# Optimization experiments

Measured on AMD Instinct MI355X. Metric: run time of the kernel, lower is better.

## Reference

```python
import jax, jax.numpy as jnp
from jax import lax

D_MODEL = 1024
BATCH = 2
SEQ = 8192
DEPTH = 2
DEC_BATCH = 128
DEC_SEQ = 8
PAST_LEN = 8192

RWKV_HEAD = 64
RWKV_HEADS = D_MODEL // RWKV_HEAD
DECAY_LORA = 64
ICL_LORA = 64
GN_EPS = 64e-5
ATT_HEAD_DIM = 64
ATT_HEADS = D_MODEL // ATT_HEAD_DIM
ATT_KV_HEADS = 4
ATT_GROUP = ATT_HEADS // ATT_KV_HEADS
WINDOW = 128
BLOCK = WINDOW
ATT_SCALE = ATT_HEAD_DIM ** -0.5
NEG = -1e30
N_A = (DEPTH + 1) // 2
N_B = DEPTH // 2
ALPHA = (2 * DEPTH) ** 0.25
BETA = (8 * DEPTH) ** -0.25
LN_EPS = 1e-5


def layer_norm(x, g, b):
    xf = x.astype(jnp.float32)
    mu = jnp.mean(xf, -1, keepdims=True)
    var = jnp.mean(jnp.square(xf - mu), -1, keepdims=True)
    return ((xf - mu) * lax.rsqrt(var + LN_EPS) * g.astype(jnp.float32) + b.astype(jnp.float32)).astype(x.dtype)


def rwkv7_mixer(x, shift_prev, wkv0, mu, w_in, w0, w1, w2, a0, a1, a2, k_k, k_a, r_k, gn_g, gn_b, w_out):
    B, T, D = x.shape
    H, N = RWKV_HEADS, RWKV_HEAD
    f32 = jnp.float32
    x_prev = jnp.concatenate([shift_prev[:, None, :].astype(x.dtype), x[:, :-1]], axis=1)
    xx = x_prev - x
    xs = x[None] + xx[None] * mu[:, None, None, :]
    rkvg = jnp.einsum('pbtd,pde->pbte', xs[:4], w_in)
    r, k, v, g = rkvg[0], rkvg[1], rkvg[2], rkvg[3]
    wl = (w0 + jnp.tanh(xs[4] @ w1) @ w2).astype(f32)
    decay = jnp.exp(-jnp.exp(-jax.nn.softplus(-wl) - 0.5))
    a = jax.nn.sigmoid((a0 + (xs[5] @ a1) @ a2).astype(f32))
    heads = lambda t: t.reshape(B, T, H, N)
    kk = heads(k.astype(f32) * k_k.astype(f32))
    kk = kk / jnp.maximum(jnp.sqrt(jnp.sum(kk * kk, -1, keepdims=True)), 1e-12)
    kf = k.astype(f32) * (1.0 + (a - 1.0) * k_a.astype(f32))
    rh, kh, vh, ah, wh = heads(r.astype(f32)), heads(kf), heads(v.astype(f32)), heads(a), heads(decay)
    seq = (jnp.moveaxis(rh, 1, 0), jnp.moveaxis(wh, 1, 0), jnp.moveaxis(kh, 1, 0),
           jnp.moveaxis(vh, 1, 0), jnp.moveaxis(kk, 1, 0), jnp.moveaxis(kk * ah, 1, 0))

    def step(S, inp):
        r_t, w_t, k_t, v_t, kk_t, b_t = inp
        sa = jnp.einsum('bhvk,bhk->bhv', S, kk_t)
        S = S * w_t[:, :, None, :] - sa[..., None] * b_t[:, :, None, :] + v_t[..., None] * k_t[:, :, None, :]
        return S, jnp.einsum('bhvk,bhk->bhv', S, r_t)

    S_fin, ys = lax.scan(step, wkv0.astype(f32), seq)
    y = jnp.moveaxis(ys, 0, 1)
    m = jnp.mean(y, -1, keepdims=True)
    var = jnp.mean(jnp.square(y - m), -1, keepdims=True)
    y = (y - m) * lax.rsqrt(var + GN_EPS) * gn_g.astype(f32).reshape(H, N) + gn_b.astype(f32).reshape(H, N)
    y = y + jnp.sum(rh * kh * r_k.astype(f32), -1, keepdims=True) * vh
    out = (y.reshape(B, T, D).astype(x.dtype) * jax.nn.silu(g)) @ w_out
    return out, x[:, -1], S_fin.astype(x.dtype)


def swa_project(x, w_in):
    B, T, _ = x.shape
    HQ, HKV = ATT_HEADS * ATT_HEAD_DIM, ATT_KV_HEADS * ATT_HEAD_DIM
    z = x @ w_in
    q = z[..., :HQ].reshape(B, T, ATT_KV_HEADS, ATT_GROUP, ATT_HEAD_DIM)
    k = z[..., HQ:HQ + HKV].reshape(B, T, ATT_KV_HEADS, ATT_HEAD_DIM)
    v = z[..., HQ + HKV:HQ + 2 * HKV].reshape(B, T, ATT_KV_HEADS, ATT_HEAD_DIM)
    gate = z[..., HQ + 2 * HKV:]
    return q, k, v, gate


def alibi_slopes():
    h = jnp.arange(1, ATT_HEADS + 1, dtype=jnp.float32)
    return jnp.exp2(-8.0 * h / ATT_HEADS).reshape(ATT_KV_HEADS, ATT_GROUP)


def window_attend(q, k, v, q_pos, k_pos, sinks):
    s = jnp.einsum('bnqhgd,bnshd->bnhgqs', q, k, preferred_element_type=jnp.float32) * ATT_SCALE
    dist = q_pos[:, :, None] - k_pos[:, None, :]
    live = (dist >= 0) & (dist < WINDOW) & (k_pos[:, None, :] >= 0)
    s = s - alibi_slopes()[None, None, :, :, None, None] * dist.astype(jnp.float32)[None, :, None, None]
    s = jnp.where(live[None, :, None, None], s, NEG)
    sink = jnp.broadcast_to(sinks.astype(jnp.float32).reshape(ATT_KV_HEADS, ATT_GROUP)[None, None, :, :, None, None],
                            s.shape[:-1] + (1,))
    p = jax.nn.softmax(jnp.concatenate([s, sink], -1), axis=-1)[..., :-1]
    return jnp.einsum('bnhgqs,bnshd->bnqhgd', p.astype(v.dtype), v)


def swa_prompt(x, w_in, sinks, w_out):
    B, T, _ = x.shape
    nb = T // BLOCK
    q, k, v, gate = swa_project(x, w_in)
    qb = q.reshape(B, nb, BLOCK, ATT_KV_HEADS, ATT_GROUP, ATT_HEAD_DIM)
    kb = k.reshape(B, nb, BLOCK, ATT_KV_HEADS, ATT_HEAD_DIM)
    vb = v.reshape(B, nb, BLOCK, ATT_KV_HEADS, ATT_HEAD_DIM)
    band = lambda t: jnp.concatenate([jnp.concatenate([jnp.zeros_like(t[:, :1]), t[:, :-1]], 1), t], 2)
    pos = jnp.arange(T, dtype=jnp.int32).reshape(nb, BLOCK)
    k_pos = jnp.concatenate([pos - BLOCK, pos], 1)
    o = window_attend(qb, band(kb), band(vb), pos, k_pos, sinks).reshape(B, T, -1)
    out = (o * jax.nn.silu(gate)) @ w_out
    keep = min(WINDOW, T)
    return out, k[:, T - keep:], v[:, T - keep:]


def swa_sample(x, buf_k, buf_v, w_in, sinks, w_out):
    B, T, _ = x.shape
    wb = buf_k.shape[1]
    q, k, v, gate = swa_project(x, w_in)
    keys = jnp.concatenate([buf_k.astype(k.dtype), k], 1)
    vals = jnp.concatenate([buf_v.astype(v.dtype), v], 1)
    q_pos = PAST_LEN + jnp.arange(T, dtype=jnp.int32)
    k_pos = jnp.concatenate([PAST_LEN - wb + jnp.arange(wb, dtype=jnp.int32), q_pos])
    o = window_attend(q[:, None], keys[:, None], vals[:, None], q_pos[None], k_pos[None], sinks)[:, 0]
    out = (o.reshape(B, T, -1) * jax.nn.silu(gate)) @ w_out
    return out, keys[:, T:], vals[:, T:]


def setup_inputs(seed: int = 0) -> dict:
    key = jax.random.key(seed)
    ks = jax.random.split(key, 26)
    f32 = jnp.float32
    D, H, N = D_MODEL, RWKV_HEADS, RWKV_HEAD
    HQ, HKV = ATT_HEADS * ATT_HEAD_DIM, ATT_KV_HEADS * ATT_HEAD_DIM
    wb = min(WINDOW, PAST_LEN)
    nrm = lambda k, shape, s: s * jax.random.normal(k, shape, f32)
    att_cols = jnp.concatenate([jnp.ones((HQ + HKV,), f32), jnp.full((HKV,), BETA, f32), jnp.ones((HQ,), f32)])
    return {
        'x_prompt': nrm(ks[0], (BATCH, SEQ, D), 1.0),
        'x_sample': nrm(ks[1], (DEC_BATCH, DEC_SEQ, D), 1.0),
        'state_wkv': nrm(ks[2], (N_A, DEC_BATCH, H, N, N), 0.3),
        'state_shift': nrm(ks[3], (N_A, DEC_BATCH, D), 1.0),
        'cache_win_k': nrm(ks[4], (N_B, DEC_BATCH, wb, ATT_KV_HEADS, ATT_HEAD_DIM), 1.0),
        'cache_win_v': nrm(ks[5], (N_B, DEC_BATCH, wb, ATT_KV_HEADS, ATT_HEAD_DIM), 1.0),
        'ln_g': 1.0 + nrm(ks[6], (DEPTH, D), 0.05),
        'ln_b': nrm(ks[7], (DEPTH, D), 0.02),
        'rwkv_mu': jax.random.uniform(ks[8], (N_A, 6, D), f32),
        'rwkv_w_in': nrm(ks[9], (N_A, 4, D, D), D ** -0.5) * jnp.array([1.0, 1.0, BETA, 1.0], f32)[None, :, None, None],
        'rwkv_w0': jax.random.uniform(ks[10], (N_A, D), f32, -6.0, 1.0),
        'rwkv_w1': nrm(ks[11], (N_A, D, DECAY_LORA), D ** -0.5),
        'rwkv_w2': nrm(ks[12], (N_A, DECAY_LORA, D), 0.5 * DECAY_LORA ** -0.5),
        'rwkv_a0': nrm(ks[13], (N_A, D), 0.3),
        'rwkv_a1': nrm(ks[14], (N_A, D, ICL_LORA), D ** -0.5),
        'rwkv_a2': nrm(ks[15], (N_A, ICL_LORA, D), 0.5 * ICL_LORA ** -0.5),
        'rwkv_k_k': 0.85 + nrm(ks[16], (N_A, D), 0.05),
        'rwkv_k_a': 1.0 + nrm(ks[17], (N_A, D), 0.05),
        'rwkv_r_k': nrm(ks[18], (N_A, H, N), 0.1),
        'rwkv_gn_g': 1.0 + nrm(ks[19], (N_A, D), 0.05),
        'rwkv_gn_b': nrm(ks[20], (N_A, D), 0.02),
        'rwkv_w_out': nrm(ks[21], (N_A, D, D), BETA * D ** -0.5),
        'att_w_in': nrm(ks[22], (N_B, D, 2 * HQ + 2 * HKV), D ** -0.5) * att_cols,
        'att_sinks': nrm(ks[23], (N_B, ATT_HEADS), 1.0),
        'att_w_out': nrm(ks[24], (N_B, HQ, D), BETA * HQ ** -0.5),
    }


def reference(x_prompt, x_sample, state_wkv, state_shift, cache_win_k, cache_win_v, ln_g, ln_b,
              rwkv_mu, rwkv_w_in, rwkv_w0, rwkv_w1, rwkv_w2, rwkv_a0, rwkv_a1, rwkv_a2, rwkv_k_k,
              rwkv_k_a, rwkv_r_k, rwkv_gn_g, rwkv_gn_b, rwkv_w_out, att_w_in, att_sinks, att_w_out):
    xp, xs = x_prompt, x_sample
    bp = xp.shape[0]
    wkv_p, sh_p, wk_p, wv_p = [], [], [], []
    wkv_s, sh_s, wk_s, wv_s = [], [], [], []
    for i in range(DEPTH):
        j = i // 2
        if i % 2 == 0:
            prm = (rwkv_mu[j], rwkv_w_in[j], rwkv_w0[j], rwkv_w1[j], rwkv_w2[j], rwkv_a0[j], rwkv_a1[j],
                   rwkv_a2[j], rwkv_k_k[j], rwkv_k_a[j], rwkv_r_k[j], rwkv_gn_g[j], rwkv_gn_b[j], rwkv_w_out[j])
            zero_shift = jnp.zeros((bp, D_MODEL), xp.dtype)
            zero_wkv = jnp.zeros((bp, RWKV_HEADS, RWKV_HEAD, RWKV_HEAD), xp.dtype)
            dp, shp, Sp = rwkv7_mixer(xp, zero_shift, zero_wkv, *prm)
            ds, shs, Ss = rwkv7_mixer(xs, state_shift[j], state_wkv[j], *prm)
            wkv_p.append(Sp); sh_p.append(shp); wkv_s.append(Ss); sh_s.append(shs)
        else:
            dp, kp, vp = swa_prompt(xp, att_w_in[j], att_sinks[j], att_w_out[j])
            ds, ksn, vsn = swa_sample(xs, cache_win_k[j], cache_win_v[j], att_w_in[j], att_sinks[j], att_w_out[j])
            wk_p.append(kp); wv_p.append(vp); wk_s.append(ksn); wv_s.append(vsn)
        xp = layer_norm(ALPHA * xp + dp, ln_g[i], ln_b[i])
        xs = layer_norm(ALPHA * xs + ds, ln_g[i], ln_b[i])
    new_wkv_prompt = jnp.stack(wkv_p)
    new_shift_prompt = jnp.stack(sh_p)
    new_win_k_prompt = jnp.stack(wk_p)
    new_win_v_prompt = jnp.stack(wv_p)
    new_wkv_sample = jnp.stack(wkv_s)
    new_shift_sample = jnp.stack(sh_s)
    new_win_k_sample = jnp.stack(wk_s)
    new_win_v_sample = jnp.stack(wv_s)
    return (xp, xs, new_wkv_prompt, new_shift_prompt, new_win_k_prompt, new_win_v_prompt,
            new_wkv_sample, new_shift_sample, new_win_k_sample, new_win_v_sample)
```

## Files before the change

### kernel.hip

```cpp
#include <hip/hip_runtime.h>
#include <hip/hip_cooperative_groups.h>
#include <stdint.h>
#include <cstdio>
namespace cg = cooperative_groups;

#ifndef PHMASK
#define PHMASK 0xFFF
#endif
#ifndef USE_BIG
#define USE_BIG 1
#endif
#ifndef PROBE
#define PROBE 0
#endif
#ifndef REPMASK
#define REPMASK 0
#endif
#ifndef MULTI_LAUNCH
#define MULTI_LAUNCH 0
#endif

typedef unsigned short bf16_t;
typedef _Float16 f16_t;
typedef __attribute__((ext_vector_type(8))) short bf16x8;
// ... 100 lines not shown
  asm volatile("s_waitcnt vmcnt(0)" ::: "memory");
  __syncthreads();
  if (threadIdx.x == 0) {
    unsigned* bar = b.bar;
    __builtin_amdgcn_s_waitcnt(0);
    unsigned nloc = b.st[0], nx = b.st[1];
    if (nloc == 0u) { xcd_barrier_complete(bar, b.x, nloc, nx); b.st[0] = nloc; b.st[1] = nx; }
    const unsigned old = xb_add(&bar[XB_XSUB(b.x)], 1u);
    const unsigned gen = old / nloc;
    if (old + 1u == (gen + 1u) * nloc) {
      __builtin_amdgcn_fence(__ATOMIC_RELEASE, "agent");
      asm volatile("s_waitcnt vmcnt(0)" ::: "memory");
      const unsigned og = xb_add(&bar[XB_TOP], 1u);
      const unsigned tg = og / nx;
      if (og + 1u == (tg + 1u) * nx) xb_add(&bar[XB_TOPGEN], 1u);
      else XB_SPIN(xb_ld(&bar[XB_TOPGEN]) == tg, bar);
      __builtin_amdgcn_fence(__ATOMIC_ACQUIRE, "agent");
      xb_add(&bar[XB_XGEN(b.x)], 1u);
      asm volatile("s_waitcnt vmcnt(0)" ::: "memory");
    } else {
      XB_SPIN(xb_ld(&bar[XB_XGEN(b.x)]) == gen, bar);
      __builtin_amdgcn_fence(__ATOMIC_ACQUIRE, "agent");
      asm volatile("s_waitcnt vmcnt(0)" ::: "memory");
    }
  }
  __syncthreads();
}

__device__ __forceinline__ unsigned short f2h_bits(float f) { const _Float16 h = (_Float16)f; return __builtin_bit_cast(unsigned short, h); }
__device__ __forceinline__ unsigned pack2h(float a, float b) { return (unsigned)f2h_bits(a) | ((unsigned)f2h_bits(b) << 16); }
__device__ __forceinline__ void transpose_tile(const float* __restrict__ src, int ld, int k0, int n0, bf16_t* __restrict__ dst, int ldd, float* tile, bool half = false) {
  const int t = threadIdx.x;
  {
    const int n = t & 63, kq = t >> 6;
#pragma unroll 4
    for (int i = 0; i < 16; i++) { const int k = i * 4 + kq; tile[k * 65 + n] = src[(size_t)(k0 + k) * ld + n0 + n]; }
  }
  __syncthreads();
  {
    const int k = t & 63, nq = t >> 6;
#pragma unroll 4
    for (int i = 0; i < 16; i++) { const int n2 = i * 4 + nq; const float v_ = tile[k * 65 + n2]; dst[(size_t)(n0 + n2) * ldd + k0 + k] = half ? f2h_bits(v_) : f2bf(v_); }
  }
  __syncthreads();
}

__device__ __forceinline__ void late_weight_prep(const Params& P, unsigned char* smem, int first, int stride) {
  float* tile = (float*)smem;
  for (int id = 1088 + first; id < 2240; id += stride) {
    if (id < 1344) { const int r = id - 1088; transpose_tile(P.w_out, DM, (r >> 4) * 64, (r & 15) * 64, P.WtOut0, DM, tile); }
    else if (id < 1984) { const int r = id - 1344; transpose_tile(P.att_w_in, 2560, (r / 40) * 64, (r % 40) * 64, P.WtIn1, DM, tile); }
    else { const int r = id - 1984; transpose_tile(P.att_w_out, DM, (r >> 4) * 64, (r & 15) * 64, P.WtOut1, DM, tile); }
  }
}
__device__ __forceinline__ void phase_prep(const Params& P, unsigned char* smem, int bid, int nb) {
  float* tile = (float*)smem;
  const int t = threadIdx.x;
  const int NITEMS = 2242 + 4352 + 130;
  for (int id = bid; id < NITEMS; id += nb) {
    if (id < 1024) { const int p = id >> 8, r = id & 255; transpose_tile(P.w_in + (size_t)p * DM * DM, DM, (r >> 4) * 64, (r & 15) * 64, P.WtIn0 + (size_t)p * DM * DM, DM, tile, true); }
    else if (id < 1040) transpose_tile(P.w1, 64, (id - 1024) * 64, 0, P.WtIn0 + (size_t)4096 * DM, DM, tile, true);
    else if (id < 1056) transpose_tile(P.a1, 64, (id - 1040) * 64, 0, P.WtIn0 + (size_t)4224 * DM, DM, tile, true);
    else if (id < 1072) transpose_tile(P.w2, DM, 0, (id - 1056) * 64, P.W2t, 64, tile);
    else if (id < 1088) transpose_tile(P.a2, DM, 0, (id - 1072) * 64, P.A2t, 64, tile);
    else if (id < 2240) { }
    else if (id < 2242) {
      uint4* z = (uint4*)(P.WtIn0 + (size_t)(id == 2240 ? 4160 : 4288) * DM);
      for (int i = t; i < 8192; i += 256) z[i] = make_uint4(0, 0, 0, 0);
      if (id == 2240) for (int i = t; i < 6 * DM; i += 256) P.MU16[i] = f2h_bits(P.mu[i]);
    } else if (id < 2242 + 4352) {
      const int it = id - 2242;
#pragma unroll
      for (int q = 0; q < 4; q++) {
        const int m = it * 4 + q;
        const float4 x = ((const float4*)xin_row(P, m))[t];
        float4 pv = make_float4(0.f, 0.f, 0.f, 0.f);
        if (m < NPR) { if ((m & (TP - 1)) != 0) pv = ((const float4*)xin_row(P, m - 1))[t]; }
        else { const int ms = m - NPR; if ((ms & 7) != 0) pv = ((const float4*)xin_row(P, m - 1))[t]; else pv = ((const float4*)(P.state_shift + (size_t)(ms >> 3) * DM))[t]; }
        uint2 xb, xxb;
        xb.x = pack2h(x.x, x.y); xb.y = pack2h(x.z, x.w);
        xxb.x = pack2h(pv.x - x.x, pv.y - x.y); xxb.y = pack2h(pv.z - x.z, pv.w - x.w);
        ((uint2*)(P.XB + (size_t)m * DM))[t] = xb;
        ((uint2*)(P.XXB + (size_t)m * DM))[t] = xxb;
      }
    } else {
      const int r = id - (2242 + 4352);
      if (r < 2) ((float4*)(P.out + OUT_SH_P + (size_t)r * DM))[t] = ((const float4*)(P.x_prompt + ((size_t)r * TP + TP - 1) * DM))[t];
      else { const int b = r - 2; ((float4*)(P.out + OUT_SH_S + (size_t)b * DM))[t] = ((const float4*)(P.x_sample + ((size_t)b * 8 + 7) * DM))[t]; }
    }
  }
}

#define LDB 48
typedef _Float16 f16x8 __attribute__((ext_vector_type(8)));
typedef _Float16 f16x2 __attribute__((ext_vector_type(2)));
__device__ __forceinline__ unsigned xs16(unsigned x, unsigned d, unsigned m) {
  const f16x2 r = __builtin_elementwise_fma(__builtin_bit_cast(f16x2, d), __builtin_bit_cast(f16x2, m), __builtin_bit_cast(f16x2, x));
  return __builtin_bit_cast(unsigned, r);
}
template <int MODE>
__device__ __forceinline__ void gemm_tile(const Params& P, unsigned char* smem, int mt, int nt) {
  constexpr int KT = (MODE == 2) ? 1 : 16;
  bf16_t* Asb[2]; bf16_t* Bsb[2];
  Asb[0] = (bf16_t*)smem; Bsb[0] = Asb[0] + 128 * LDB; Asb[1] = Bsb[0] + 128 * LDB; Bsb[1] = Asb[1] + 128 * LDB;
  const int t = threadIdx.x, lane = t & 63, w = t >> 6;
  const int wm = w >> 1, wn = w & 1;
  const int g = lane >> 4, lc = lane & 15;
  const int lr = t >> 2, lc4 = t & 3;
  const int m0 = mt * 128, n0 = nt * 128;

  const bf16_t* Ap; const bf16_t* A2p = nullptr; const bf16_t* mup = nullptr; const bf16_t* Bp; int lda, ldb;
  if (MODE == 1) {
    const int p = (nt < 32) ? (nt >> 3) : (4 + (nt - 32));
    Ap = P.XB; A2p = P.XXB; lda = DM; mup = P.MU16 + (size_t)p * DM;
    Bp = P.WtIn0 + (size_t)((nt < 32) ? n0 : (4096 + (nt - 32) * 128)) * DM; ldb = DM;
  } else if (MODE == 2) {
    Ap = (nt < 8) ? P.H1 : P.H2; lda = 64;
    Bp = ((nt < 8) ? P.W2t : P.A2t) + (size_t)((nt & 7) * 128) * 64; ldb = 64;
  } else if (MODE == 3) { Ap = P.Gb; lda = DM; Bp = P.WtOut0 + (size_t)n0 * DM; ldb = DM; }
  else if (MODE == 4 || MODE == 6) { Ap = P.Rb; lda = DM; Bp = P.WtIn1 + (size_t)n0 * DM; ldb = DM; }
  else { Ap = P.Gb; lda = DM; Bp = P.WtOut1 + (size_t)n0 * DM; ldb = DM; }

  f32x4 acc[4][4];
#pragma unroll
  for (int i = 0; i < 4; i++)
#pragma unroll
    for (int j = 0; j < 4; j++) acc[i][j] = (f32x4){0.f, 0.f, 0.f, 0.f};

  u32x4 ra[2][2][2], rb[2][2][2], ra2[2][2][2], rmu[2][2];
  const unsigned voffA = (unsigned)(lr * lda + lc4 * 8) * 2u;
  const unsigned voffB = (unsigned)(lr * ldb + lc4 * 8) * 2u;
  const char* baseA = (const char*)(Ap + (size_t)m0 * lda);
  const char* baseA2 = (const char*)(A2p + (size_t)m0 * lda);
  const char* baseB = (const char*)Bp;
#define LOADH(S_, kt_, H_) do { if ((kt_) < KT) { \
    _Pragma("unroll") for (int ii_ = 0; ii_ < 2; ii_++) { \
      const size_t uo_ = ((size_t)(64 * ii_) * lda + (size_t)(kt_) * 64 + 32 * (H_)) * 2; \
      const size_t uob_ = ((size_t)(64 * ii_) * ldb + (size_t)(kt_) * 64 + 32 * (H_)) * 2; \
      ra[S_][H_][ii_] = *(const u32x4*)(baseA + uo_ + voffA); \
      if (MODE == 1) ra2[S_][H_][ii_] = *(const u32x4*)(baseA2 + uo_ + voffA); \
      rb[S_][H_][ii_] = *(const u32x4*)(baseB + uob_ + voffB); \
    } \
    if (MODE == 1) rmu[S_][H_] = *(const u32x4*)(mup + (kt_) * 64 + 32 * (H_) + lc4 * 8); \
  } } while (0)
#define STOREH(S_, H_, B_) do { \
    _Pragma("unroll") for (int ii_ = 0; ii_ < 2; ii_++) { \
      const int row_ = lr + 64 * ii_; \
      u32x4 av_ = ra[S_][H_][ii_]; \
      if (MODE == 1) { \
        const u32x4 xv_ = ra[S_][H_][ii_], dv_ = ra2[S_][H_][ii_], mv_ = rmu[S_][H_]; \
        av_ = (u32x4){xs16(xv_.x, dv_.x, mv_.x), xs16(xv_.y, dv_.y, mv_.y), xs16(xv_.z, dv_.z, mv_.z), xs16(xv_.w, dv_.w, mv_.w)}; \
      } \
      *(u32x4*)(Asb[B_] + row_ * LDB + lc4 * 8) = av_; \
      *(u32x4*)(Bsb[B_] + row_ * LDB + lc4 * 8) = rb[S_][H_][ii_]; \
    } \
  } while (0)
#define COMPUTE_SUB(B_) do { if (!(MODE == 6 && PROBE == 3)) { \
    bf16x8 af[4], bfr[4]; \
    _Pragma("unroll") for (int i = 0; i < 4; i++) af[i] = *(const bf16x8*)(Bsb[B_] + (wn * 64 + i * 16 + lc) * LDB + g * 8); \
    _Pragma("unroll") for (int j = 0; j < 4; j++) bfr[j] = *(const bf16x8*)(Asb[B_] + (wm * 64 + j * 16 + lc) * LDB + g * 8); \
    _Pragma("unroll") for (int i = 0; i < 4; i++) \
      _Pragma("unroll") for (int j = 0; j < 4; j++) { \
        if (MODE == 1) acc[i][j] = __builtin_amdgcn_mfma_f32_16x16x32_f16(__builtin_bit_cast(f16x8, af[i]), __builtin_bit_cast(f16x8, bfr[j]), acc[i][j], 0, 0, 0); \
        else acc[i][j] = __builtin_amdgcn_mfma_f32_16x16x32_bf16(af[i], bfr[j], acc[i][j], 0, 0, 0); \
      } \
  } } while (0)
// ... 38 lines not shown
    }
  }
#pragma unroll
  for (int i = 0; i < 4; i++) {
    const int nl = wn * 64 + i * 16 + 4 * g;
#pragma unroll
    for (int j = 0; j < 4; j++) {
      const int m = m0 + wm * 64 + j * 16 + lc;
      const f32x4 v = acc[i][j];
      if (MODE == 1) {
        if (nt < 32) {
          const int p = nt >> 3, c = (nt & 7) * 128 + nl;
          bf16_t* dst = (p == 0) ? P.Rb : (p == 1) ? P.Kb : (p == 2) ? P.Vb : P.Gb;
          uint2 o; o.x = pack2(v[0], v[1]); o.y = pack2(v[2], v[3]);
          *(uint2*)(dst + (size_t)m * DM + c) = o;
        } else if (nl < 64) {
          uint2 o;
          if (nt == 32) { o.x = pack2(tanhf(v[0]), tanhf(v[1])); o.y = pack2(tanhf(v[2]), tanhf(v[3])); *(uint2*)(P.H1 + (size_t)m * 64 + nl) = o; }
          else { o.x = pack2(v[0], v[1]); o.y = pack2(v[2], v[3]); *(uint2*)(P.H2 + (size_t)m * 64 + nl) = o; }
        }
      } else if (MODE == 2) {
        const int c = (nt & 7) * 128 + nl;
        f16_t o[4];
        if (nt < 8) {
          const float4 w0v = *(const float4*)(P.w0 + c);
          const float ws[4] = {w0v.x, w0v.y, w0v.z, w0v.w};
#pragma unroll
          for (int r = 0; r < 4; r++) o[r] = (f16_t)(sigmoidf_(ws[r] + v[r]) * 0.60653065971f);
          *(uint2*)(((f16_t*)(P.out + OUT_Y)) + (size_t)m * DM + c) = *(uint2*)o;
        } else {
          const float4 a0v = *(const float4*)(P.a0 + c);
          const float as_[4] = {a0v.x, a0v.y, a0v.z, a0v.w};
#pragma unroll
          for (int r = 0; r < 4; r++) o[r] = (f16_t)sigmoidf_(as_[r] + v[r]);
          *(uint2*)(((f16_t*)(P.out + OUT_Y) + (size_t)NTOK * DM) + (size_t)m * DM + c) = *(uint2*)o;
        }
      } else if (MODE == 3 || MODE == 5) {
        const int c = n0 + nl;
        float4 res;
        if (MODE == 3) res = *(const float4*)(xin_row(P, m) + c);
        else { const uint2 rb2 = *(const uint2*)(P.Rb + (size_t)m * DM + c); res = make_float4(__uint_as_float(rb2.x << 16), __uint_as_float(rb2.x & 0xffff0000u), __uint_as_float(rb2.y << 16), __uint_as_float(rb2.y & 0xffff0000u)); }
        float4 o = make_float4(v[0] + ALPHA_F * res.x, v[1] + ALPHA_F * res.y, v[2] + ALPHA_F * res.z, v[3] + ALPHA_F * res.w);
        *(float4*)(P.out + OUT_Y + (size_t)m * DM + c) = o;
      } else if (MODE == 6) {
        uint2 o; o.x = pack2(v[0], v[1]); o.y = pack2(v[2], v[3]);
        *(uint2*)(P.XB + (size_t)(m & 4095) * DM + ((n0 + nl) & 1023)) = o;
      } else if (MODE == 4) {
        uint2 o; o.x = pack2(v[0], v[1]); o.y = pack2(v[2], v[3]);
        if (nt < 8) { *(uint2*)(P.Kb + (size_t)m * DM + n0 + nl) = o; }
        else if (nt >= 12) { *(uint2*)(P.Vb + (size_t)m * DM + (nt - 12) * 128 + nl) = o; }
        else {
          const bool isk = nt < 10;
          const int ck = (nt & 1) * 128 + nl;
          bf16_t* K1 = P.XB; bf16_t* V1 = P.XB + (size_t)NTOK * 256; bf16_t* VT1 = P.XB + (size_t)NTOK * 512;
          *(uint2*)((isk ? K1 : V1) + (size_t)m * 256 + ck) = o;
          const float4 fo = make_float4(v[0], v[1], v[2], v[3]);
          if (m < NPR) {
            const int b = m >> 13, tt = m & (TP - 1);
            if (!isk) {
              const int hk = ck >> 6, d = ck & 63;
              bf16_t* vt = VT1 + ((size_t)((b * 4 + hk) * 64 + d)) * TP + tt;
              vt[0] = f2bf(v[0]); vt[TP] = f2bf(v[1]); vt[2 * TP] = f2bf(v[2]); vt[3 * TP] = f2bf(v[3]);
            }
            if (tt >= TP - 128) *(float4*)(P.out + (isk ? OUT_WK_P : OUT_WV_P) + ((size_t)(b * 128 + tt - (TP - 128))) * 256 + ck) = fo;
          } else {
            const int ms = m - NPR, b = ms >> 3, tt = ms & 7;
            *(float4*)(P.out + (isk ? OUT_WK_S : OUT_WV_S) + ((size_t)(b * 128 + 120 + tt)) * 256 + ck) = fo;
          }
        }
      }
    }
  }
}
#define LDBG 80
template <int MODE>
__device__ __forceinline__ void gemm_tile_big(const Params& P, unsigned char* smem, int mt, int nt) {
  bf16_t* As = (bf16_t*)smem;
  bf16_t* Bs = As + 256 * LDBG;
  const int t = threadIdx.x, lane = t & 63, w = __builtin_amdgcn_readfirstlane((int)(threadIdx.x >> 6));
  const int wm = w >> 1, wn = w & 1;
  const int g = lane >> 4, lc = lane & 15;
  const int lrow = t >> 3, lch = t & 7;
  const int m0 = mt * 256, n0 = nt * 128;
  const bf16_t* Ap = (MODE == 4) ? P.Rb : P.Gb;
  const bf16_t* Bp = ((MODE == 3) ? P.WtOut0 : (MODE == 4) ? P.WtIn1 : P.WtOut1) + (size_t)n0 * DM;
  f32x4 acc[4][8];
#pragma unroll
  for (int i = 0; i < 4; i++)
#pragma unroll
    for (int j = 0; j < 8; j++) acc[i][j] = (f32x4){0.f, 0.f, 0.f, 0.f};
  u32x4 ra[8], rb[4];
  const unsigned voff = (unsigned)(lrow * DM + lch * 8) * 2u;
  const char* baseA = (const char*)(Ap + (size_t)m0 * DM);
  const char* baseB = (const char*)Bp;
#define BIG_LOAD(kt_) do { \
    _Pragma("unroll") for (int i_ = 0; i_ < 8; i_++) ra[i_] = *(const u32x4*)(baseA + ((size_t)(32 * i_) * DM + (size_t)(kt_) * 64) * 2 + voff); \
    _Pragma("unroll") for (int i_ = 0; i_ < 4; i_++) rb[i_] = *(const u32x4*)(baseB + ((size_t)(32 * i_) * DM + (size_t)(kt_) * 64) * 2 + voff); \
  } while (0)
  BIG_LOAD(0);
  for (int kt = 0; kt < 16; kt++) {
    __syncthreads();
#pragma unroll
    for (int i = 0; i < 8; i++) *(u32x4*)(As + (lrow + 32 * i) * LDBG + lch * 8) = ra[i];
#pragma unroll
    for (int i = 0; i < 4; i++) *(u32x4*)(Bs + (lrow + 32 * i) * LDBG + lch * 8) = rb[i];
    __syncthreads();
    if (kt + 1 < 16) BIG_LOAD(kt + 1);
#pragma unroll
    for (int ks = 0; ks < 2; ks++) {
      bf16x8 af[4];
#pragma unroll
      for (int i = 0; i < 4; i++) af[i] = *(const bf16x8*)(Bs + (wn * 64 + i * 16 + lc) * LDBG + ks * 32 + g * 8);
#pragma unroll
      for (int jh = 0; jh < 2; jh++) {
        bf16x8 bfr[4];
#pragma unroll
        for (int j = 0; j < 4; j++) bfr[j] = *(const bf16x8*)(As + (wm * 128 + (jh * 4 + j) * 16 + lc) * LDBG + ks * 32 + g * 8);
#pragma unroll
        for (int i = 0; i < 4; i++)
#pragma unroll
          for (int j = 0; j < 4; j++) acc[i][jh * 4 + j] = __builtin_amdgcn_mfma_f32_16x16x32_bf16(af[i], bfr[j], acc[i][jh * 4 + j], 0, 0, 0);
      }
    }
  }
#pragma unroll
  for (int i = 0; i < 4; i++) {
    const int nl = wn * 64 + i * 16 + 4 * g;
#pragma unroll
    for (int j = 0; j < 8; j++) {
      const int m = m0 + wm * 128 + j * 16 + lc;
      const f32x4 v = acc[i][j];
      if (MODE == 3 || MODE == 5) {
        const int c = n0 + nl;
        float4 res;
        if (MODE == 3) res = *(const float4*)(xin_row(P, m) + c);
        else { const uint2 rb2 = *(const uint2*)(P.Rb + (size_t)m * DM + c); res = make_float4(__uint_as_float(rb2.x << 16), __uint_as_float(rb2.x & 0xffff0000u), __uint_as_float(rb2.y << 16), __uint_as_float(rb2.y & 0xffff0000u)); }
        *(float4*)(P.out + OUT_Y + (size_t)m * DM + c) = make_float4(v[0] + ALPHA_F * res.x, v[1] + ALPHA_F * res.y, v[2] + ALPHA_F * res.z, v[3] + ALPHA_F * res.w);
      } else {
        uint2 o; o.x = pack2(v[0], v[1]); o.y = pack2(v[2], v[3]);
        if (nt < 8) { *(uint2*)(P.Kb + (size_t)m * DM + n0 + nl) = o; }
        else if (nt >= 12) { *(uint2*)(P.Vb + (size_t)m * DM + (nt - 12) * 128 + nl) = o; }
        else {
          const bool isk = nt < 10;
          const int ck = (nt & 1) * 128 + nl;
          bf16_t* K1 = P.XB; bf16_t* V1 = P.XB + (size_t)NTOK * 256; bf16_t* VT1 = P.XB + (size_t)NTOK * 512;
          *(uint2*)((isk ? K1 : V1) + (size_t)m * 256 + ck) = o;
          const float4 fo = make_float4(v[0], v[1], v[2], v[3]);
          if (m < NPR) {
            const int b = m >> 13, tt = m & (TP - 1);
            if (!isk) {
              const int hk = ck >> 6, d = ck & 63;
              bf16_t* vt = VT1 + ((size_t)((b * 4 + hk) * 64 + d)) * TP + tt;
              vt[0] = f2bf(v[0]); vt[TP] = f2bf(v[1]); vt[2 * TP] = f2bf(v[2]); vt[3 * TP] = f2bf(v[3]);
            }
            if (tt >= TP - 128) *(float4*)(P.out + (isk ? OUT_WK_P : OUT_WV_P) + ((size_t)(b * 128 + tt - (TP - 128))) * 256 + ck) = fo;
          } else {
            const int ms = m - NPR, b = ms >> 3, tt = ms & 7;
            *(float4*)(P.out + (isk ? OUT_WK_S : OUT_WV_S) + ((size_t)(b * 128 + 120 + tt)) * 256 + ck) = fo;
          }
        }
      }
    }
  }
}
__device__ __forceinline__ void gemm1_part(const Params& P, unsigned char* smem, int part, int first, int stride) {
  const int nnt = part ? 16 : 18;
  for (int tile = first; tile < 136 * nnt; tile += stride) {
    const int mt = tile % 136, ntl = tile / 136;
    const int nt = part ? ((ntl < 8) ? ntl : (24 + ntl - 8)) : ((ntl < 16) ? (8 + ntl) : (32 + ntl - 16));
    gemm_tile<1>(P, smem, mt, nt);
  }
}
template <int MODE>
__device__ __forceinline__ void gemm_phase(const Params& P, unsigned char* smem, int bid, int nb) {
  constexpr int NT = (MODE == 1) ? 34 : (MODE == 2) ? 16 : (MODE == 4 || MODE == 6) ? 20 : 8;
#if USE_BIG
  if (MODE == 4) {
    for (int tile = bid; tile < 68 * NT; tile += nb) gemm_tile_big<MODE>(P, smem, tile % 68, tile / 68);
    return;
  }
  if (MODE == 3 || MODE == 5) {
    for (int tile = bid; tile < 64 * NT; tile += nb) gemm_tile_big<MODE>(P, smem, tile % 64, tile / 64);
    for (int id = bid; id < 8 * NT; id += nb) gemm_tile<MODE>(P, smem, 128 + (id % 8), id / 8);
    return;
  }
#endif
  const int ntiles = 136 * NT;
  for (int tile = bid; tile < ntiles; tile += nb) gemm_tile<MODE>(P, smem, tile % 136, tile / 136);
}

#define TS 8
#define REC 392
typedef float f32x2 __attribute__((ext_vector_type(2)));
__device__ __forceinline__ f32x2 pkfma(f32x2 a, f32x2 b, f32x2 c) { return __builtin_elementwise_fma(a, b, c); }
#define DPP_ADD(x, ctrl) ((x) + __builtin_bit_cast(float, __builtin_amdgcn_update_dpp(0, __builtin_bit_cast(int, (x)), (ctrl), 0xF, 0xF, true)))
__device__ __forceinline__ float wave_sum_fast(float x) {
  x = DPP_ADD(x, 0xB1); x = DPP_ADD(x, 0x4E); x = DPP_ADD(x, 0x141); x = DPP_ADD(x, 0x140);
  const int xi = __builtin_bit_cast(int, x);
  const float t0 = __builtin_bit_cast(float, __builtin_amdgcn_readlane(xi, 0)), t1 = __builtin_bit_cast(float, __builtin_amdgcn_readlane(xi, 16));
  const float t2 = __builtin_bit_cast(float, __builtin_amdgcn_readlane(xi, 32)), t3 = __builtin_bit_cast(float, __builtin_amdgcn_readlane(xi, 48));
  return (t0 + t1) + (t2 + t3);
}
#define LD8(dst, ptr) do { _Pragma("unroll") for (int j4_ = 0; j4_ < 4; j4_++) { const f32x4 v_ = *(const f32x4*)((ptr) + 4 * j4_); \
    dst[2 * j4_] = (f32x2){v_[0], v_[1]}; dst[2 * j4_ + 1] = (f32x2){v_[2], v_[3]}; } } while (0)

template <int INIT  , bool USEV, bool WRITEY>
__device__ __forceinline__ void scan_unit(const Params& P, float* ws, int lane, int tok0, int nsteps, int h, const float* init_ptr, float* fin) {
  const int rq = lane >> 2, q = lane & 3;
  f32x2 s[4][8];
#pragma unroll
  for (int i = 0; i < 4; i++)
#pragma unroll
    for (int j = 0; j < 8; j++) {
      if (INIT == 1) s[i][j] = (f32x2){((rq + 16 * i) == (16 * q + 2 * j)) ? 1.f : 0.f, ((rq + 16 * i) == (16 * q + 2 * j + 1)) ? 1.f : 0.f};
      else s[i][j] = (f32x2){0.f, 0.f};
    }
  if (INIT == 2) {
#pragma unroll
    for (int i = 0; i < 4; i++) LD8(s[i], init_ptr + (size_t)(rq + 16 * i) * 64 + 16 * q);
  }
  const int c = h * 64 + lane;
  const float kkc = P.k_k[c], kac = P.k_a[c], rkc = P.r_k[c];
  const int crow = h * 64 + rq + 16 * q;
  const float gng = P.gn_g[crow], gnb = P.gn_b[crow];
  const f16_t* EW = ((const f16_t*)(P.out + OUT_Y));
  const f16_t* AA = ((const f16_t*)(P.out + OUT_Y) + (size_t)NTOK * DM);

  bf16_t rk[TS], rv[TS], rr[TS]; f16_t ra_[TS], re_[TS]; float rn_[TS];
#define LOAD_RAW(tb) do { const size_t ub_ = (size_t)(tok0 + (tb)) * DM; \
    const bf16_t* kb_ = P.Kb + ub_; const f16_t* ab_ = AA + ub_; const f16_t* eb_ = EW + ub_; const bf16_t* vb_ = P.Vb + ub_; const bf16_t* rb_ = P.Rb + ub_; \
    _Pragma("unroll") for (int tt_ = 0; tt_ < TS; tt_++) { const unsigned off_ = (unsigned)(tt_ * DM + c); \
    rn_[tt_] = P.INVN[(size_t)(tok0 + (tb) + tt_) * 16 + h]; rk[tt_] = kb_[off_]; ra_[tt_] = ab_[off_]; re_[tt_] = eb_[off_]; if (USEV) rv[tt_] = vb_[off_]; if (WRITEY) rr[tt_] = rb_[off_]; } } while (0)
  LOAD_RAW(0);
  for (int t0 = 0; t0 < nsteps; t0 += TS) {
    {
      float gcum = 1.f;
#pragma unroll
      for (int tt = 0; tt < TS; tt++) {
        const float kraw = bf2f(rk[tt]);
        const float a = (float)ra_[tt];
        const float wd = __expf(-(float)re_[tt]);
        const float kkv = kraw * kkc * rn_[tt];
        const float kf = kraw * (1.f + (a - 1.f) * kac);
        float* rec = ws + tt * REC;
        rec[lane] = kkv * gcum;
        gcum *= wd;
        const float ginv = __builtin_amdgcn_rcpf(gcum);
        rec[128 + lane] = kf * ginv; rec[192 + lane] = kkv * a * ginv;
        if (WRITEY) {
          const float r = bf2f(rr[tt]);
          rec[256 + lane] = r * gcum;
          const float bonus = wave_sum_fast(r * kf * rkc);
          if (lane == 0) rec[384] = bonus;
// ... 11 lines not shown
      f32x2 o2[8], b2[8], kf2[8];
      LD8(o2, rec + 16 * q);
      LD8(b2, rec + 192 + 16 * q);
      if (USEV) LD8(kf2, rec + 128 + 16 * q);
      f32x2 nsa2[4];
      {
        f32x2 acc[4];
#pragma unroll
        for (int i = 0; i < 4; i++) acc[i] = s[i][0] * o2[0];
#pragma unroll
        for (int j = 1; j < 8; j++)
#pragma unroll
          for (int i = 0; i < 4; i++) acc[i] = pkfma(s[i][j], o2[j], acc[i]);
#pragma unroll
        for (int i = 0; i < 4; i++) { const float t = -quad_sum(acc[i][0] + acc[i][1]); nsa2[i] = (f32x2){t, t}; }
      }
      float vv[4];
      if (USEV) {
#pragma unroll
        for (int i = 0; i < 4; i++) vv[i] = rec[320 + rq + 16 * i];
      }
      if (WRITEY) LD8(o2, rec + 256 + 16 * q);
#pragma unroll
      for (int i = 0; i < 4; i++) {
#pragma unroll
        for (int j = 0; j < 8; j++) s[i][j] = pkfma(nsa2[i], b2[j], s[i][j]);
        if (USEV) {
          const f32x2 vv2 = (f32x2){vv[i], vv[i]};
#pragma unroll
          for (int j = 0; j < 8; j++) s[i][j] = pkfma(vv2, kf2[j], s[i][j]);
        }
      }
      if (WRITEY) {
        float y[4];
        {
          f32x2 acc[4];
#pragma unroll
          for (int i = 0; i < 4; i++) acc[i] = s[i][0] * o2[0];
#pragma unroll
          for (int j = 1; j < 8; j++)
#pragma unroll
            for (int i = 0; i < 4; i++) acc[i] = pkfma(s[i][j], o2[j], acc[i]);
#pragma unroll
          for (int i = 0; i < 4; i++) y[i] = quad_sum(acc[i][0] + acc[i][1]);
        }
        const float ysel = (q == 0) ? y[0] : (q == 1) ? y[1] : (q == 2) ? y[2] : y[3];
        const float vsel = (q == 0) ? vv[0] : (q == 1) ? vv[1] : (q == 2) ? vv[2] : vv[3];
        const float mean = wave_sum_fast(ysel) * (1.f / 64.f);
        const float ex2 = wave_sum_fast(ysel * ysel) * (1.f / 64.f);
        const float var = fmaxf(ex2 - mean * mean, 0.f);
        float yo = (ysel - mean) * rsqrtf(var + 64e-5f) * gng + gnb + rec[384] * vsel;
        const size_t off = (size_t)(tok0 + t0 + tt) * DM + crow;
        const float gt = bf2f(P.Gb[off]);
        yo *= gt * sigmoidf_(gt);
        P.Gb[off] = f2bf(yo);
      }
    }
    {
      f32x2 ge[8];
      LD8(ge, ws + TS * REC + 16 * q);
#pragma unroll
      for (int i = 0; i < 4; i++)
#pragma unroll
        for (int j = 0; j < 8; j++) s[i][j] *= ge[j];
    }
    __builtin_amdgcn_wave_barrier();
    asm volatile("s_waitcnt lgkmcnt(0)" ::: "memory");
  }
  if (fin) {
#pragma unroll
    for (int i = 0; i < 4; i++)
#pragma unroll
      for (int j4 = 0; j4 < 4; j4++)
        *(f32x4*)(fin + (size_t)(rq + 16 * i) * 64 + 16 * q + 4 * j4) = (f32x4){s[i][2 * j4][0], s[i][2 * j4][1], s[i][2 * j4 + 1][0], s[i][2 * j4 + 1][1]};
  }
}

__device__ __forceinline__ void phase_scan1(const Params& P, unsigned char* smem, int bid, int nb) {
  const int lane = threadIdx.x & 63, w = __builtin_amdgcn_readfirstlane((int)(threadIdx.x >> 6));
  float* ws = (float*)smem + w * (TS * REC + 64);
  float* Ploc = P.out + OUT_WK_S;
  float* Sloc = P.out + OUT_WV_S;
  const int hb = nb >> 1;
  if (bid >= hb) { gemm1_part(P, smem, 1, bid - hb, nb - hb); return; }
  for (int u = w * hb + bid; u < NBH * (NC - 1) * 2; u += 4 * hb) {
    const int kind = (u ^ (u / (4 * hb))) & 1, rest = u >> 1;
    const int c = rest % (NC - 1), bh = rest / (NC - 1);
    const int tok0 = (bh >> 4) * TP + c * CL, h = bh & 15;
    float* fin = (kind ? Ploc : Sloc) + (size_t)(bh * (NC - 1) + c) * 4096;
    if (kind) scan_unit<1, false, false>(P, ws, lane, tok0, CL, h, nullptr, fin);
    else scan_unit<0, true, false>(P, ws, lane, tok0, CL, h, nullptr, fin);
  }
}
__device__ __forceinline__ void phase_scan2(const Params& P, unsigned char* smem, int bid, int nb) {
  const int lane = threadIdx.x & 63, w = __builtin_amdgcn_readfirstlane((int)(threadIdx.x >> 6));
  float* ws = (float*)smem + w * 256;
  float* Ploc = P.out + OUT_WK_S;
  float* Sloc = P.out + OUT_WV_S;
  for (int item = bid; item < NBH * 4; item += nb) {
    const int bh = item >> 2, row0 = (item & 3) * 16 + w * 4;
    float s[4];
    {
      const float* S0 = Sloc + (size_t)(bh * (NC - 1)) * 4096;
#pragma unroll
      for (int r = 0; r < 4; r++) s[r] = S0[(row0 + r) * 64 + lane];
    }
    for (int c = 1; c < NC - 1; c++) {
      const float* Pc = Ploc + (size_t)(bh * (NC - 1) + c) * 4096;
      float* Sc = Sloc + (size_t)(bh * (NC - 1) + c) * 4096;
      float acc[4];
#pragma unroll
      for (int r = 0; r < 4; r++) { acc[r] = Sc[(row0 + r) * 64 + lane]; ws[r * 64 + lane] = s[r]; }
      __builtin_amdgcn_wave_barrier();
      asm volatile("s_waitcnt lgkmcnt(0)" ::: "memory");
#pragma unroll 1
      for (int hf = 0; hf < 2; hf++) {
        float p[32];
#pragma unroll
        for (int i = 0; i < 32; i++) p[i] = Pc[(hf * 32 + i) * 64 + lane];
#pragma unroll
        for (int r = 0; r < 4; r++) {
#pragma unroll
          for (int i4 = 0; i4 < 8; i4++) {
            const float4 sv = *(const float4*)(ws + r * 64 + hf * 32 + 4 * i4);
            acc[r] = fmaf(sv.x, p[4 * i4], acc[r]); acc[r] = fmaf(sv.y, p[4 * i4 + 1], acc[r]);
            acc[r] = fmaf(sv.z, p[4 * i4 + 2], acc[r]); acc[r] = fmaf(sv.w, p[4 * i4 + 3], acc[r]);
          }
        }
      }
      __builtin_amdgcn_wave_barrier();
      asm volatile("s_waitcnt lgkmcnt(0)" ::: "memory");
#pragma unroll
      for (int r = 0; r < 4; r++) { s[r] = acc[r]; Sc[(row0 + r) * 64 + lane] = acc[r]; }
    }
  }
}
__device__ __forceinline__ void phase_scan3(const Params& P, unsigned char* smem, int bid, int nb) {
  const int lane = threadIdx.x & 63, w = __builtin_amdgcn_readfirstlane((int)(threadIdx.x >> 6));
  float* ws = (float*)smem + w * (TS * REC + 64);
  float* Sloc = P.out + OUT_WV_S;
  const int hb = nb >> 1;
  if (bid < hb) {
    for (int u = w * hb + bid; u < NBH * NC; u += 4 * hb) {
      const int bh = u >> 5, c = u & 31;
      const int tok0 = (bh >> 4) * TP + c * CL, h = bh & 15;
      const float* ip = (c > 0) ? (Sloc + (size_t)(bh * (NC - 1) + c - 1) * 4096) : nullptr;
      float* fin = (c == NC - 1) ? (P.out + OUT_WKV_P + (size_t)bh * 4096) : nullptr;
      if (c > 0) scan_unit<2, true, true>(P, ws, lane, tok0, CL, h, ip, fin);
      else scan_unit<0, true, true>(P, ws, lane, tok0, CL, h, ip, fin);
    }
  } else {
    for (int sb = w * (nb - hb) + (bid - hb); sb < 2048; sb += 4 * (nb - hb))
      scan_unit<2, true, true>(P, ws, lane, NPR + (sb >> 4) * 8, 8, sb & 15, P.state_wkv + (size_t)sb * 4096, P.out + OUT_WKV_S + (size_t)sb * 4096);
    __syncthreads();
    late_weight_prep(P, smem, bid - hb, nb - hb);
  }
}

__device__ __forceinline__ void phase_ln(const Params& P, int layer, int bid, int nb) {
  const int lane = threadIdx.x & 63, w = __builtin_amdgcn_readfirstlane((int)(threadIdx.x >> 6));
  const float* gg = P.ln_g + layer * DM; const float* bb = P.ln_b + layer * DM;
  for (int tok = bid * 4 + w; tok < NTOK; tok += nb * 4) {
    f32x4* row = (f32x4*)(P.out + OUT_Y + (size_t)tok * DM);
    f32x4 v[4];
    float sum = 0.f;
#pragma unroll
    for (int i = 0; i < 4; i++) { v[i] = row[lane + 64 * i]; sum += v[i][0] + v[i][1] + v[i][2] + v[i][3]; }
// ... 183 lines not shown
      }
    }
#pragma unroll
    for (int i = 0; i < 8; i++) {
      int dist; bool live;
      if (ksel < 2) { const int j = lane + 64 * ksel; dist = 128 + i - j; live = (j > i); }
      else { dist = i - lane; live = (lane <= i); }
      sc[ksel][i] = live ? (acc[i] * 0.125f - slope * (float)dist) : -1e30f;
    }
  }
#pragma unroll
  for (int i = 0; i < 8; i++) {
    float mx = fmaxf(fmaxf(sc[0][i], sc[1][i]), sc[2][i]);
    mx = fmaxf(wave_max(mx), sink);
    const float p0 = __expf(sc[0][i] - mx), p1 = __expf(sc[1][i] - mx), p2 = __expf(sc[2][i] - mx);
    const float den = wave_sum(p0 + p1 + p2) + __expf(sink - mx);
    const float inv = 1.f / den;
    ps[i * 136 + lane] = p0 * inv; ps[i * 136 + 64 + lane] = p1 * inv;
    if (lane < 8) ps[i * 136 + 128 + lane] = p2 * inv;
  }
  __syncthreads();
#pragma unroll 4
  for (int it = 0; it < 8; it++) {
    const int idx = t + 256 * it; const int row = idx >> 4, c4 = idx & 15;
    *(float4*)(kv + row * 64 + c4 * 4) = *(const float4*)(P.cache_v + ((size_t)(b * 128 + row)) * 256 + hk * 64 + c4 * 4);
  }
#pragma unroll
  for (int it = 0; it < 2; it++) {
    const int idx = t + 256 * it; const int r8 = idx >> 6, d = idx & 63;
    kv[(128 + r8) * 64 + d] = bf2f(V1[(size_t)(tok0 + r8) * 256 + hk * 64 + d]);
  }
  __syncthreads();
  float o[8];
#pragma unroll
  for (int i = 0; i < 8; i++) o[i] = 0.f;
#pragma unroll 2
  for (int j0 = 0; j0 < 136; j0 += 4) {
    const float v0 = kv[(j0) * 64 + lane], v1 = kv[(j0 + 1) * 64 + lane], v2 = kv[(j0 + 2) * 64 + lane], v3 = kv[(j0 + 3) * 64 + lane];
#pragma unroll
    for (int i = 0; i < 8; i++) {
      const float4 pa = *(const float4*)(ps + i * 136 + j0);
      o[i] = fmaf(pa.x, v0, o[i]); o[i] = fmaf(pa.y, v1, o[i]); o[i] = fmaf(pa.z, v2, o[i]); o[i] = fmaf(pa.w, v3, o[i]);
    }
  }
#pragma unroll
  for (int i = 0; i < 8; i++) {
    const size_t off = (size_t)(tok0 + i) * DM + h * 64 + lane;
    const float gt = bf2f(G1[off]);
    AO[off] = f2bf(o[i] * gt * sigmoidf_(gt));
  }
}
__device__ __forceinline__ void phase_attn(const Params& P, unsigned char* smem, int bid, int nb) {
#if PROBE == 7
  for (int item = bid; item < 1024; item += nb) attn_prompt_item(P, smem, item);
#elif PROBE == 8
  for (int item = bid; item < 512; item += nb) attn_sample_item(P, smem, item);
#endif
  for (int item = bid; item < 1024 + 512; item += nb) {
    if (item < 1024) attn_prompt_item(P, smem, item);
    else attn_sample_item(P, smem, item - 1024);
  }
}

#if MULTI_LAUNCH
#define PH_BARRIER(ph)
#else
#define PH_BARRIER(ph) do { if ((ph) + 1 < P.phase_end) xcd_barrier(xb); } while (0)
#endif
#define RUN_PH(ph, call) do { if (P.phase_begin <= (ph) && (ph) < P.phase_end) { if ((REPMASK >> (ph)) & 1) { call; PH_BARRIER(ph); } call; PH_BARRIER(ph); } } while (0)

__global__ void __launch_bounds__(256, 2) fwd_kernel(Params P) {
  __shared__ __attribute__((aligned(16))) unsigned char smem[SMEM_BYTES];
  const int bid = blockIdx.x, nb = gridDim.x;
#if !MULTI_LAUNCH
  __shared__ uint4 xb_words;
  if (threadIdx.x == 0) xb_words = make_uint4(0u, 0u, 0u, 0u);
  __syncthreads();
  XcdBarrier xb = xcd_barrier_post(P.bar, (volatile LAS unsigned*)&xb_words);
#endif
#if (PHMASK >> 0) & 1
  RUN_PH(0, phase_prep(P, smem, bid, nb));
#endif
#if (PHMASK >> 1) & 1
  RUN_PH(1, gemm1_part(P, smem, 0, bid, nb));
#endif
#if (PHMASK >> 2) & 1
  RUN_PH(2, gemm_phase<2>(P, smem, bid, nb));
#endif
#if (PHMASK >> 3) & 1
  RUN_PH(3, phase_scan1(P, smem, bid, nb));
#endif
#if (PHMASK >> 4) & 1
  RUN_PH(4, phase_scan2(P, smem, bid, nb));
#endif
#if (PHMASK >> 5) & 1
  RUN_PH(5, phase_scan3(P, smem, bid, nb));
#endif
#if (PHMASK >> 6) & 1
  RUN_PH(6, gemm_phase<3>(P, smem, bid, nb));
#endif
#if (PHMASK >> 7) & 1
  RUN_PH(7, phase_ln(P, 0, bid, nb));
#endif
#if (PHMASK >> 8) & 1
  RUN_PH(8, gemm_phase<4>(P, smem, bid, nb));
#endif
#if (PHMASK >> 9) & 1
  RUN_PH(9, phase_attn(P, smem, bid, nb));
#endif
#if (PHMASK >> 10) & 1
  RUN_PH(10, gemm_phase<5>(P, smem, bid, nb));
#endif
#if (PHMASK >> 11) & 1
  RUN_PH(11, phase_ln(P, 1, bid, nb));
#endif
#if PROBE && PROBE < 7
  xcd_barrier(xb);
  gemm_phase<6>(P, smem, bid, nb);
#endif
#if !MULTI_LAUNCH
  if (P.phase_end > NPHASE) cg::this_grid().sync();
#endif
}

extern "C" void kernel_launch(void* const* d_in, const int* in_sizes, int n_in, void* d_out, int out_size, void* d_ws, size_t ws_size, hipStream_t stream) {
  Params P{};
  P.x_prompt = (const float*)d_in[0]; P.x_sample = (const float*)d_in[1]; P.state_wkv = (const float*)d_in[2]; P.state_shift = (const float*)d_in[3];
  P.cache_k = (const float*)d_in[4]; P.cache_v = (const float*)d_in[5]; P.ln_g = (const float*)d_in[6]; P.ln_b = (const float*)d_in[7];
  P.mu = (const float*)d_in[8]; P.w_in = (const float*)d_in[9]; P.w0 = (const float*)d_in[10]; P.w1 = (const float*)d_in[11]; P.w2 = (const float*)d_in[12];
  P.a0 = (const float*)d_in[13]; P.a1 = (const float*)d_in[14]; P.a2 = (const float*)d_in[15]; P.k_k = (const float*)d_in[16]; P.k_a = (const float*)d_in[17];
  P.r_k = (const float*)d_in[18]; P.gn_g = (const float*)d_in[19]; P.gn_b = (const float*)d_in[20]; P.w_out = (const float*)d_in[21];
  P.att_w_in = (const float*)d_in[22]; P.att_sinks = (const float*)d_in[23]; P.att_w_out = (const float*)d_in[24];
  P.out = (float*)d_out;
  unsigned char* ws = (unsigned char*)d_ws;
  size_t off = 0;
  auto take = [&](size_t bytes) { unsigned char* p = ws + off; off += (bytes + 255) & ~(size_t)255; return p; };
  P.bar = (unsigned*)take(16384);
  P.WtIn0 = (bf16_t*)take((size_t)4352 * DM * 2);
  P.W2t = (bf16_t*)take((size_t)DM * 64 * 2);
  P.A2t = (bf16_t*)take((size_t)DM * 64 * 2);
  P.WtOut0 = (bf16_t*)take((size_t)DM * DM * 2);
  P.WtIn1 = (bf16_t*)take((size_t)2560 * DM * 2);
  P.WtOut1 = (bf16_t*)take((size_t)DM * DM * 2);
  P.XB = (bf16_t*)take((size_t)NTOK * DM * 2);
  P.XXB = (bf16_t*)take((size_t)NTOK * DM * 2);
  P.Rb = (bf16_t*)take((size_t)NTOK * DM * 2);
  P.Kb = (bf16_t*)take((size_t)NTOK * DM * 2);
  P.Vb = (bf16_t*)take((size_t)NTOK * DM * 2);
  P.Gb = (bf16_t*)take((size_t)NTOK * DM * 2);
  P.H1 = (bf16_t*)take((size_t)NTOK * 64 * 2);
  P.H2 = (bf16_t*)take((size_t)NTOK * 64 * 2);
  P.MU16 = (bf16_t*)take((size_t)6 * DM * 2);
  P.INVN = (float*)take((size_t)NTOK * 16 * 4);
  if (off > ws_size) { fprintf(stderr, "workspace too small: need %zu have %zu\n", off, ws_size); return; }
#if MULTI_LAUNCH
  for (int ph = 0; ph < NPHASE; ph++) {
    P.phase_begin = ph; P.phase_end = ph + 1;
    hipLaunchKernelGGL(fwd_kernel, dim3(512), dim3(256), 0, stream, P);
  }
#else
  static int grid_blocks = 0;
  if (!grid_blocks) {
    int dev = 0, cus = 0, per_cu = 0;
    hipGetDevice(&dev);
    hipDeviceGetAttribute(&cus, hipDeviceAttributeMultiprocessorCount, dev);
    hipOccupancyMaxActiveBlocksPerMultiprocessor(&per_cu, fwd_kernel, 256, 0);
    if (per_cu > 2) per_cu = 2;
// ... 11 lines not shown
```

Before: 1.361 ms.

## Route prompt K/V input projection through big 256x128 tiles with prefused token-shift mixing

In prep, the token-shift mixed inputs (x + dx*mu1, x + dx*mu2) for prompt rows are precomputed as fp16 into Rb/Gb. Phase 1 then runs the prompt-row K and V projection columns through the larger 256x128 gemm_tile_big (new MODE 7, fp16 MFMA), which also computes per-head k_k-scaled squared norms and writes inverse norms to INVN. The remaining sample rows and other column tiles stay on the small-tile path. This aims to cut A/B reloads and raise MFMA efficiency for the largest GEMM, at the cost of extra prep writes and a new epilogue that must match the existing normalization semantics.

```diff
diff --git a/kernel.hip b/kernel.hip
--- a/kernel.hip
+++ b/kernel.hip
@@ -206,6 +206,15 @@
         xxb.x = pack2h(pv.x - x.x, pv.y - x.y); xxb.y = pack2h(pv.z - x.z, pv.w - x.w);
         ((uint2*)(P.XB + (size_t)m * DM))[t] = xb;
         ((uint2*)(P.XXB + (size_t)m * DM))[t] = xxb;
+        if (m < NPR) {
+          const float4 m1 = ((const float4*)(P.mu + 1 * DM))[t], m2 = ((const float4*)(P.mu + 2 * DM))[t];
+          const float dx = pv.x - x.x, dy = pv.y - x.y, dz = pv.z - x.z, dw = pv.w - x.w;
+          uint2 s1, s2;
+          s1.x = pack2h(fmaf(dx, m1.x, x.x), fmaf(dy, m1.y, x.y)); s1.y = pack2h(fmaf(dz, m1.z, x.z), fmaf(dw, m1.w, x.w));
+          s2.x = pack2h(fmaf(dx, m2.x, x.x), fmaf(dy, m2.y, x.y)); s2.y = pack2h(fmaf(dz, m2.z, x.z), fmaf(dw, m2.w, x.w));
+          ((uint2*)(P.Rb + (size_t)m * DM))[t] = s1;
+          ((uint2*)(P.Gb + (size_t)m * DM))[t] = s2;
+        }
       }
     } else {
       const int r = id - (2242 + 4352);
@@ -410,8 +419,8 @@
   const int g = lane >> 4, lc = lane & 15;
   const int lrow = t >> 3, lch = t & 7;
   const int m0 = mt * 256, n0 = nt * 128;
-  const bf16_t* Ap = (MODE == 4) ? P.Rb : P.Gb;
-  const bf16_t* Bp = ((MODE == 3) ? P.WtOut0 : (MODE == 4) ? P.WtIn1 : P.WtOut1) + (size_t)n0 * DM;
+  const bf16_t* Ap = (MODE == 7) ? ((nt < 16) ? P.Rb : P.Gb) : (MODE == 4) ? P.Rb : P.Gb;
+  const bf16_t* Bp = ((MODE == 7) ? P.WtIn0 : (MODE == 3) ? P.WtOut0 : (MODE == 4) ? P.WtIn1 : P.WtOut1) + (size_t)n0 * DM;
   f32x4 acc[4][8];
 #pragma unroll
   for (int i = 0; i < 4; i++)
@@ -447,10 +456,17 @@
 #pragma unroll
         for (int i = 0; i < 4; i++)
 #pragma unroll
-          for (int j = 0; j < 4; j++) acc[i][jh * 4 + j] = __builtin_amdgcn_mfma_f32_16x16x32_bf16(af[i], bfr[j], acc[i][jh * 4 + j], 0, 0, 0);
-      }
-    }
-  }
+          for (int j = 0; j < 4; j++) {
+            if (MODE == 7) acc[i][jh * 4 + j] = __builtin_amdgcn_mfma_f32_16x16x32_f16(__builtin_bit_cast(f16x8, af[i]), __builtin_bit_cast(f16x8, bfr[j]), acc[i][jh * 4 + j], 0, 0, 0);
+            else acc[i][jh * 4 + j] = __builtin_amdgcn_mfma_f32_16x16x32_bf16(af[i], bfr[j], acc[i][jh * 4 + j], 0, 0, 0);
+          }
+      }
+    }
+  }
+  float ssq[8];
+#pragma unroll
+  for (int j = 0; j < 8; j++) ssq[j] = 0.f;
+  const int hh7 = (nt & 7) * 2 + wn;
 #pragma unroll
   for (int i = 0; i < 4; i++) {
     const int nl = wn * 64 + i * 16 + 4 * g;
@@ -458,7 +474,16 @@
     for (int j = 0; j < 8; j++) {
       const int m = m0 + wm * 128 + j * 16 + lc;
       const f32x4 v = acc[i][j];
-      if (MODE == 3 || MODE == 5) {
+      if (MODE == 7) {
+        uint2 o; o.x = pack2(v[0], v[1]); o.y = pack2(v[2], v[3]);
+        *(uint2*)(((nt < 16) ? P.Kb : P.Vb) + (size_t)m * DM + (nt & 7) * 128 + nl) = o;
+        if (nt < 16) {
+          const float4 kq = *(const float4*)(P.k_k + hh7 * 64 + i * 16 + 4 * g);
+          const float q0 = __uint_as_float(o.x << 16) * kq.x, q1 = __uint_as_float(o.x & 0xffff0000u) * kq.y;
+          const float q2 = __uint_as_float(o.y << 16) * kq.z, q3 = __uint_as_float(o.y & 0xffff0000u) * kq.w;
+          ssq[j] = fmaf(q0, q0, ssq[j]); ssq[j] = fmaf(q1, q1, ssq[j]); ssq[j] = fmaf(q2, q2, ssq[j]); ssq[j] = fmaf(q3, q3, ssq[j]);
+        }
+      } else if (MODE == 3 || MODE == 5) {
         const int c = n0 + nl;
         float4 res;
         if (MODE == 3) res = *(const float4*)(xin_row(P, m) + c);
@@ -490,13 +515,30 @@
       }
     }
   }
-}
-__device__ __forceinline__ void gemm1_part(const Params& P, unsigned char* smem, int part, int first, int stride) {
-  const int nnt = part ? 16 : 18;
-  for (int tile = first; tile < 136 * nnt; tile += stride) {
-    const int mt = tile % 136, ntl = tile / 136;
-    const int nt = part ? ((ntl < 8) ? ntl : (24 + ntl - 8)) : ((ntl < 16) ? (8 + ntl) : (32 + ntl - 16));
-    gemm_tile<1>(P, smem, mt, nt);
+  if (MODE == 7 && nt < 16) {
+#pragma unroll
+    for (int j = 0; j < 8; j++) {
+      float sj = ssq[j];
+      sj += __shfl_xor(sj, 16); sj += __shfl_xor(sj, 32);
+      if (g == 0) P.INVN[(size_t)(m0 + wm * 128 + j * 16 + lc) * 16 + hh7] = __builtin_amdgcn_rsqf(fmaxf(sj, 1e-24f));
+    }
+  }
+}
+template <int PART>
+__device__ __forceinline__ void gemm1_part(const Params& P, unsigned char* smem, int first, int stride) {
+  if (PART == 1) {
+    for (int tile = first; tile < 136 * 16; tile += stride) {
+      const int mt = tile % 136, ntl = tile / 136;
+      gemm_tile<1>(P, smem, mt, (ntl < 8) ? ntl : (24 + ntl - 8));
+    }
+  } else {
+    for (int tile = first; tile < 64 * 16; tile += stride) gemm_tile_big<7>(P, smem, tile % 64, 8 + tile / 64);
+    for (int id = first; id < 128 + 272; id += stride) {
+      int mt, nt;
+      if (id < 128) { mt = 128 + (id % 8); nt = 8 + id / 8; }
+      else { const int t2 = id - 128; mt = t2 % 136; nt = 32 + t2 / 136; }
+      gemm_tile<1>(P, smem, mt, nt);
+    }
   }
 }
 template <int MODE>
@@ -674,7 +716,7 @@
   float* Ploc = P.out + OUT_WK_S;
   float* Sloc = P.out + OUT_WV_S;
   const int hb = nb >> 1;
-  if (bid >= hb) { gemm1_part(P, smem, 1, bid - hb, nb - hb); return; }
+  if (bid >= hb) { gemm1_part<1>(P, smem, bid - hb, nb - hb); return; }
   for (int u = w * hb + bid; u < NBH * (NC - 1) * 2; u += 4 * hb) {
     const int kind = (u ^ (u / (4 * hb))) & 1, rest = u >> 1;
     const int c = rest % (NC - 1), bh = rest / (NC - 1);
@@ -1024,7 +1066,7 @@
   RUN_PH(0, phase_prep(P, smem, bid, nb));
 #endif
 #if (PHMASK >> 1) & 1
-  RUN_PH(1, gemm1_part(P, smem, 0, bid, nb));
+  RUN_PH(1, gemm1_part<0>(P, smem, bid, nb));
 #endif
 #if (PHMASK >> 2) & 1
   RUN_PH(2, gemm_phase<2>(P, smem, bid, nb));
```

Measured after the change: 1.345 ms. No clear change (-1.2%).
